# Kernel tuning notes

Measured on AMD Instinct MI355X. Metric: run time of the kernel, lower is better.

## Reference

```python
"""One inference step (prompt group + sample group) of a hybrid gated-parallel decoder trunk.

Per layer (post-norm, DeepNorm residual scaling, adaLN conditioning on c):
  x <- LN1(alpha*x + 0.5*g1*SwiGLU_1(x*(1+s1)+b1))            (macaron half-step FFN)
  u  = x*(1+s2)+b2
  x <- LN2(alpha*x + g2*W_out(sig(gA)*P_A(RG-LRU branch) + sig(gB)*P_B(chunk-gMLP branch)))
  x <- LN3(alpha*x + 0.5*g3*SwiGLU_2(x*(1+s3)+b3))            (macaron half-step FFN)
The two token mixers read the same modulated input u through ONE combined input projection
whose columns are split into [rnn_x | rnn_gate | gmlp_u | gmlp_v | gate_A | gate_B].

Inputs:
  x_prompt   (BATCH, SEQ, D_MODEL)          positions 0..SEQ-1
  x_sample   (DEC_BATCH, DEC_SEQ, D_MODEL)  positions PAST_LEN..PAST_LEN+DEC_SEQ-1
  state_conv (DEPTH, DEC_BATCH, CONV_W-1, D_RNN)  last 3 conv-input rows of the RG-LRU branch
  state_h    (DEPTH, DEC_BATCH, D_RNN)            RG-LRU hidden state after PAST_LEN tokens
  c_prompt   (BATCH, D_MODEL), c_sample (DEC_BATCH, D_MODEL)  conditioning vectors
  weights (leading DEPTH axis).
Outputs (tuple):
  y_prompt        (BATCH, SEQ, D_MODEL)
  y_sample        (DEC_BATCH, DEC_SEQ, D_MODEL)
  new_conv_prompt (DEPTH, BATCH, CONV_W-1, D_RNN)
  new_h_prompt    (DEPTH, BATCH, D_RNN)
  new_conv_sample (DEPTH, DEC_BATCH, CONV_W-1, D_RNN)
  new_h_sample    (DEPTH, DEC_BATCH, D_RNN)
  new_v_sample    (DEPTH, DEC_BATCH, DEC_SEQ, D_GMLP)  normalised v rows of the new chunk
"""
import jax, jax.numpy as jnp
from jax import lax

D_MODEL = 2048
BATCH = 4
SEQ = 2048
DEPTH = 1
DEC_BATCH = 128
DEC_SEQ = 4

D_RNN = D_MODEL // 2
RNN_BLOCKS = 16
RNN_BW = D_RNN // RNN_BLOCKS
CONV_W = 4
LRU_C = 8.0
D_GMLP = D_MODEL // 2
CHUNK = 128
GMLP_GROUPS = 8
GMLP_GW = D_GMLP // GMLP_GROUPS
D_FF = 5632
ALPHA = (2.0 * DEPTH) ** 0.25
BETA = (8.0 * DEPTH) ** -0.25
LN_EPS = 1e-5
N_MOD = 9
IN_COLS = 2 * D_RNN + 2 * D_GMLP + 2 * D_MODEL


def layer_norm(x, g, b):
    xf = x.astype(jnp.float32)
    mu = jnp.mean(xf, axis=-1, keepdims=True)
    var = jnp.mean(jnp.square(xf - mu), axis=-1, keepdims=True)
    y = (xf - mu) * lax.rsqrt(var + LN_EPS)
    return (y * g.astype(jnp.float32) + b.astype(jnp.float32)).astype(x.dtype)


def swiglu(u, w_gu, w_down):
    gv = u @ w_gu
    g, v = jnp.split(gv, 2, axis=-1)
    return (jax.nn.silu(g) * v) @ w_down


def causal_conv(xpad, w, b):
    T = xpad.shape[1] - CONV_W + 1
    out = b
    for k in range(CONV_W):
        out = out + xpad[:, k:k + T] * w[k]
    return out


def rg_lru(x, h0, wa, ba, wx, bx, lam, reset_first):
    B, T, _ = x.shape
    f32 = jnp.float32
    xf = x.astype(f32)
    xb = xf.reshape(B, T, RNN_BLOCKS, RNN_BW)
    r = jax.nn.sigmoid(jnp.einsum('btnd,nde->btne', xb, wa.astype(f32)).reshape(B, T, D_RNN) + ba.astype(f32))
    i = jax.nn.sigmoid(jnp.einsum('btnd,nde->btne', xb, wx.astype(f32)).reshape(B, T, D_RNN) + bx.astype(f32))
    log_a = -LRU_C * r * jax.nn.softplus(-lam.astype(f32))
    a = jnp.exp(log_a)
    mult = jnp.sqrt(-jnp.expm1(2.0 * log_a))
    if reset_first:
        mult = jnp.where((jnp.arange(T) == 0)[None, :, None], 1.0, mult)
    bt = mult * i * xf

    def step(h, ab):
        a_t, b_t = ab
        h = a_t * h + b_t
        return h, h

    hT, ys = lax.scan(step, h0.astype(f32), (jnp.swapaxes(a, 0, 1), jnp.swapaxes(bt, 0, 1)))
    return jnp.swapaxes(ys, 0, 1), hT


def chunk_spatial_mix(v, w_s, b_s):
    B, T, _ = v.shape
    n = min(T, CHUNK)
    mask = jnp.tril(jnp.ones((n, n), dtype=bool))
    w = jnp.where(mask[None], w_s[:, :n, :n], 0.0)
    vb = v.reshape(B, T // n, n, GMLP_GROUPS, GMLP_GW)
    s = jnp.einsum('gts,bcsgd->bctgd', w, vb) + jnp.transpose(b_s[:, :n])[None, None, :, :, None]
    return s.reshape(B, T, D_GMLP)


def token_mixing(u, conv_buf, h0, reset_first, p):
    proj = u @ p['w_in']
    o1 = D_RNN
    o2 = o1 + D_RNN
    o3 = o2 + D_GMLP
    o4 = o3 + D_GMLP
    o5 = o4 + D_MODEL
    xr, gr, gu, gv, ga, gb = (proj[..., :o1], proj[..., o1:o2], proj[..., o2:o3],
                              proj[..., o3:o4], proj[..., o4:o5], proj[..., o5:])
    xpad = jnp.concatenate([conv_buf.astype(xr.dtype), xr], axis=1)
    new_buf = xpad[:, -(CONV_W - 1):]
    xc = causal_conv(xpad, p['conv_w'], p['conv_b'])
    y_lru, hT = rg_lru(xc, h0, p['lru_wa'], p['lru_ba'], p['lru_wx'], p['lru_bx'], p['lru_lambda'], reset_first)
    y_a = (y_lru.astype(u.dtype) * jax.nn.gelu(gr)) @ p['w_pa']
    vn = layer_norm(gv, p['gmlp_ln_g'], p['gmlp_ln_b'])
    s = chunk_spatial_mix(vn, p['gmlp_ws'], p['gmlp_bs'])
    y_b = (gu * s) @ p['w_pb']
    m = jax.nn.sigmoid(ga) * y_a + jax.nn.sigmoid(gb) * y_b
    return m @ p['w_out'], new_buf, hT.astype(u.dtype), vn


def decoder_layer(x, c, conv_buf, h0, reset_first, p):
    mod = jax.nn.silu(c) @ p['w_ada'] + p['b_ada']
    mod = mod.reshape(c.shape[0], 1, N_MOD, D_MODEL)
    sh1, sc1, g1, sh2, sc2, g2, sh3, sc3, g3 = [mod[:, :, k] for k in range(N_MOD)]
    ln_g, ln_b = p['ln_g'], p['ln_b']
    u = x * (1.0 + sc1) + sh1
    x = layer_norm(ALPHA * x + 0.5 * g1 * swiglu(u, p['ffn1_w_gu'], p['ffn1_w_down']), ln_g[0], ln_b[0])
    u = x * (1.0 + sc2) + sh2
    mix, new_buf, hT, vn = token_mixing(u, conv_buf, h0, reset_first, p)
    x = layer_norm(ALPHA * x + g2 * mix, ln_g[1], ln_b[1])
    u = x * (1.0 + sc3) + sh3
    x = layer_norm(ALPHA * x + 0.5 * g3 * swiglu(u, p['ffn2_w_gu'], p['ffn2_w_down']), ln_g[2], ln_b[2])
    return x, new_buf, hT, vn


def setup_inputs(seed: int = 0) -> dict:
    key = jax.random.key(seed)
    ks = jax.random.split(key, 32)
    f32 = jnp.float32
    L = DEPTH

    def nrm(k, shape, scale):
        return jax.random.normal(k, shape, f32) * scale

    a8 = jax.random.uniform(ks[20], (L, D_RNN), f32, 0.9, 0.999)
    a = a8 ** (1.0 / LRU_C)
    lam = jnp.log(a) - jnp.log1p(-a)
    return {
        'x_prompt': nrm(ks[0], (BATCH, SEQ, D_MODEL), 1.0),
        'x_sample': nrm(ks[1], (DEC_BATCH, DEC_SEQ, D_MODEL), 1.0),
        'state_conv': nrm(ks[2], (L, DEC_BATCH, CONV_W - 1, D_RNN), 1.0),
        'state_h': nrm(ks[3], (L, DEC_BATCH, D_RNN), 0.5),
        'c_prompt': nrm(ks[4], (BATCH, D_MODEL), 1.0),
        'c_sample': nrm(ks[5], (DEC_BATCH, D_MODEL), 1.0),
        'w_ada': nrm(ks[6], (L, D_MODEL, N_MOD * D_MODEL), 0.5 * D_MODEL ** -0.5),
        'b_ada': nrm(ks[7], (L, N_MOD * D_MODEL), 0.02),
        'ffn1_w_gu': nrm(ks[8], (L, D_MODEL, 2 * D_FF), D_MODEL ** -0.5),
        'ffn1_w_down': nrm(ks[9], (L, D_FF, D_MODEL), BETA * D_FF ** -0.5),
        'ffn2_w_gu': nrm(ks[10], (L, D_MODEL, 2 * D_FF), D_MODEL ** -0.5),
        'ffn2_w_down': nrm(ks[11], (L, D_FF, D_MODEL), BETA * D_FF ** -0.5),
        'w_in': nrm(ks[12], (L, D_MODEL, IN_COLS), D_MODEL ** -0.5),
        'conv_w': nrm(ks[13], (L, CONV_W, D_RNN), CONV_W ** -0.5),
        'conv_b': nrm(ks[14], (L, D_RNN), 0.02),
        'lru_wa': nrm(ks[15], (L, RNN_BLOCKS, RNN_BW, RNN_BW), RNN_BW ** -0.5),
        'lru_ba': nrm(ks[16], (L, D_RNN), 0.02),
        'lru_wx': nrm(ks[17], (L, RNN_BLOCKS, RNN_BW, RNN_BW), RNN_BW ** -0.5),
        'lru_bx': nrm(ks[18], (L, D_RNN), 0.02),
        'lru_lambda': lam,
        'gmlp_ln_g': 1.0 + nrm(ks[21], (L, D_GMLP), 0.02),
        'gmlp_ln_b': nrm(ks[22], (L, D_GMLP), 0.02),
        'gmlp_ws': nrm(ks[23], (L, GMLP_GROUPS, CHUNK, CHUNK), CHUNK ** -0.5),
        'gmlp_bs': 1.0 + nrm(ks[24], (L, GMLP_GROUPS, CHUNK), 0.1),
        'w_pa': nrm(ks[25], (L, D_RNN, D_MODEL), D_RNN ** -0.5),
        'w_pb': nrm(ks[26], (L, D_GMLP, D_MODEL), D_GMLP ** -0.5),
        'w_out': nrm(ks[27], (L, D_MODEL, D_MODEL), BETA * D_MODEL ** -0.5),
        'ln_g': 1.0 + nrm(ks[28], (L, 3, D_MODEL), 0.02),
        'ln_b': nrm(ks[29], (L, 3, D_MODEL), 0.02),
    }


def reference(x_prompt, x_sample, state_conv, state_h, c_prompt, c_sample,
              w_ada, b_ada, ffn1_w_gu, ffn1_w_down, ffn2_w_gu, ffn2_w_down,
              w_in, conv_w, conv_b, lru_wa, lru_ba, lru_wx, lru_bx, lru_lambda,
              gmlp_ln_g, gmlp_ln_b, gmlp_ws, gmlp_bs, w_pa, w_pb, w_out, ln_g, ln_b):
    yp, ys = x_prompt, x_sample
    bp = x_prompt.shape[0]
    conv_p, h_p, conv_s, h_s, v_s = [], [], [], [], []
    for l in range(DEPTH):
        p = {
            'w_ada': w_ada[l], 'b_ada': b_ada[l],
            'ffn1_w_gu': ffn1_w_gu[l], 'ffn1_w_down': ffn1_w_down[l],
            'ffn2_w_gu': ffn2_w_gu[l], 'ffn2_w_down': ffn2_w_down[l],
            'w_in': w_in[l], 'conv_w': conv_w[l], 'conv_b': conv_b[l],
            'lru_wa': lru_wa[l], 'lru_ba': lru_ba[l], 'lru_wx': lru_wx[l], 'lru_bx': lru_bx[l],
            'lru_lambda': lru_lambda[l],
            'gmlp_ln_g': gmlp_ln_g[l], 'gmlp_ln_b': gmlp_ln_b[l],
            'gmlp_ws': gmlp_ws[l], 'gmlp_bs': gmlp_bs[l],
            'w_pa': w_pa[l], 'w_pb': w_pb[l], 'w_out': w_out[l],
            'ln_g': ln_g[l], 'ln_b': ln_b[l],
        }
        zero_buf = jnp.zeros((bp, CONV_W - 1, D_RNN), x_prompt.dtype)
        zero_h = jnp.zeros((bp, D_RNN), jnp.float32)
        yp, cbp, hbp, _ = decoder_layer(yp, c_prompt, zero_buf, zero_h, True, p)
        ys, cbs, hbs, vns = decoder_layer(ys, c_sample, state_conv[l], state_h[l], False, p)
        conv_p.append(cbp)
        h_p.append(hbp)
        conv_s.append(cbs)
        h_s.append(hbs)
        v_s.append(vns)
    return (yp, ys, jnp.stack(conv_p), jnp.stack(h_p), jnp.stack(conv_s), jnp.stack(h_s), jnp.stack(v_s))
```

## Files before the change

### kernel.hip

```cpp
#include <hip/hip_runtime.h>
#include <hip/hip_cooperative_groups.h>
#include <cstdio>
#include <cstdint>
namespace cg = cooperative_groups;

#define REPEAT_PH -1
#ifndef ONE_LAUNCH
#define ONE_LAUNCH 1
#endif

#define LAS __attribute__((address_space(3)))
typedef unsigned short bf16_t;
typedef short bf16x8 __attribute__((ext_vector_type(8)));
typedef float f32x4 __attribute__((ext_vector_type(4)));
typedef float f32x2 __attribute__((ext_vector_type(2)));
typedef unsigned u32x4 __attribute__((ext_vector_type(4)));
typedef unsigned u32x2 __attribute__((ext_vector_type(2)));

constexpr int DM = 2048, NP = 8192, NS = 512, MR = NP + NS, DFF = 5632, DR = 1024, INC = 8192, NMOD = 9 * DM;
constexpr int SEQ = 2048, NSEG = 32, SEGL = 64;
constexpr float ALPHA = 1.189207115002721f;
constexpr float LN_EPS = 1e-5f;
constexpr int NWAVES = 8;

// ... 147 lines not shown
#pragma unroll
                    for (int n = 0; n < 2; ++n) { const f32x4 xv = *(const f32x4*)(xrow + bj * HALF + n * 16); *(f32x4*)(orow + bj * HALF + n * 16) = xv * ALPHA + gv[bj][n] * acc[ai][bj][m][n]; }
                asm volatile("" ::: "memory"); }
    }
};
struct EpiMerge {
    static constexpr bool PERM = true, HAS_MID = true;
    const bf16_t* PROJ; bf16_t* O;
    __device__ __forceinline__ void mid(f32x4 (&acc)[2][2][4][2], const Unit& u, int wr, int wc, int fr, int fq) const {
        unsigned off = (unsigned)((u.pm * BM + wr * 64 + fr) * INC + u.pn * BM + wc * 32 + 8 * fq) * 2u;
        asm volatile("" : "+v"(off));
        const char* base = (const char*)PROJ;
#pragma unroll
        for (int ai = 0; ai < 2; ++ai) {
#pragma unroll
            for (int m = 0; m < 4; ++m) { const unsigned ro = off + (unsigned)((ai * HALF + m * 16) * INC * 2);
#pragma unroll
                for (int bj = 0; bj < 2; ++bj) { const u32x4 a = *(const u32x4*)(base + ro + (4096 + bj * HALF) * 2), b = *(const u32x4*)(base + ro + (6144 + bj * HALF) * 2);
#pragma unroll
                    for (int q = 0; q < 4; ++q) { const float a0 = fminf(fmaxf(bflo(a[q]), -30.f), 30.f), a1 = fminf(fmaxf(bfhi(a[q]), -30.f), 30.f), b0 = fminf(fmaxf(bflo(b[q]), -30.f), 30.f), b1 = fminf(fmaxf(bfhi(b[q]), -30.f), 30.f);
                        const float r0 = (1.0f + __expf(-b0)) * __builtin_amdgcn_rcpf(1.0f + __expf(-a0)), r1 = (1.0f + __expf(-b1)) * __builtin_amdgcn_rcpf(1.0f + __expf(-a1));
                        acc[ai][bj][m][q >> 1][(q & 1) * 2] *= r0; acc[ai][bj][m][q >> 1][(q & 1) * 2 + 1] *= r1; } } }
            asm volatile("" ::: "memory"); }
    }
    __device__ __forceinline__ void operator()(const f32x4 (&acc)[2][2][4][2], const Unit& u, int wr, int wc, int fr, int fq) const {
        const int row0 = u.pm * BM + wr * 64 + fr, col0 = u.pn * BM + wc * 32 + 8 * fq;
#pragma unroll
        for (int ai = 0; ai < 2; ++ai)
#pragma unroll
            for (int m = 0; m < 4; ++m) { const size_t row = (size_t)(row0 + ai * HALF + m * 16); const bf16_t* pr = PROJ + row * INC + 6144 + col0; bf16_t* orow = O + row * DM + col0;
#pragma unroll
                for (int bj = 0; bj < 2; ++bj) { const u32x4 b = *(const u32x4*)(pr + bj * HALF); u32x4 w;
#pragma unroll
                    for (int q = 0; q < 4; ++q) { const float b0 = fminf(fmaxf(bflo(b[q]), -30.f), 30.f), b1 = fminf(fmaxf(bfhi(b[q]), -30.f), 30.f);
                        w[q] = cvt_pk_bf16(acc[ai][bj][m][q >> 1][(q & 1) * 2] * sigmoid_fast(b0), acc[ai][bj][m][q >> 1][(q & 1) * 2 + 1] * sigmoid_fast(b1)); }
                    *(u32x4*)(orow + bj * HALF) = w; }
                asm volatile("" ::: "memory"); }
    }
};

template <class Epi, class Sched>
__device__ __forceinline__ void gemm_phase(LAS unsigned char* lds, const Gemm g, const Sched& S, const Epi& E) {
    int tid_ = threadIdx.x; asm volatile("" : "+v"(tid_));
    const int tid = tid_, wid = __builtin_amdgcn_readfirstlane(tid >> 6), lane = tid & 63, wr = wid >> 2, wc = wid & 3, fr = lane & 15, fq = lane >> 4;
    unsigned voffA[2], voffB[2];
#pragma unroll
    for (int i = 0; i < 2; ++i) { int R, C; stage_rc(tid * 16 + i * 8192, R, C); const int Rb = Epi::PERM ? ((R & ~31) + perm32(R & 31)) : R;
        voffA[i] = (unsigned)(R * g.lda + C) * 2u; voffB[i] = (unsigned)(Rb * g.ldb + C) * 2u; }
    const size_t kstep = (size_t)(BK * 2);
    const size_t hA = (size_t)HALF * g.lda * 2, hB = (size_t)HALF * g.ldb * 2;
    const unsigned ldsw = (unsigned)wid * 1024u;
    const int aoff = lds_byte(wr * 64 + fr, fq * 8), boff = lds_byte(wc * 32 + fr, fq * 8);
#define PG8_SA(b, h) (((b) * 2 + (h)) * HTB)
#define PG8_SB(b, h) ((4 + (b) * 2 + (h)) * HTB)
#define PG8_STAGE(bufoff, gbase, voff) do { _Pragma("unroll") for (int _i = 0; _i < 2; ++_i) \
        __builtin_amdgcn_global_load_lds((const unsigned*)((const char*)(gbase) + (voff)[_i]), (LAS unsigned*)(lds + (bufoff) + ldsw + _i * 8192), 16, 0, 0); } while (0)
#define PG8_LDA(dst, b, h) do { _Pragma("unroll") for (int m = 0; m < 4; ++m) _Pragma("unroll") for (int k = 0; k < 2; ++k) dst[m][k] = *(const LAS bf16x8*)(lds + PG8_SA(b, h) + aoff + m * 2048 + k * 1024); } while (0)
#define PG8_LDB(dst, b, h) do { _Pragma("unroll") for (int n = 0; n < 2; ++n) _Pragma("unroll") for (int k = 0; k < 2; ++k) dst[n][k] = *(const LAS bf16x8*)(lds + PG8_SB(b, h) + boff + n * 2048 + k * 1024); } while (0)
#define PG8_MMA(ai, bj, At, Bt) do { __builtin_amdgcn_s_setprio(1); _Pragma("unroll") for (int m = 0; m < 4; ++m) _Pragma("unroll") for (int n = 0; n < 2; ++n) _Pragma("unroll") for (int k = 0; k < 2; ++k) \
        acc[ai][bj][m][n] = __builtin_amdgcn_mfma_f32_16x16x32_bf16(Bt[n][k], At[m][k], acc[ai][bj][m][n], 0, 0, 0); __builtin_amdgcn_s_setprio(0); } while (0)
#define PG8_WAIT_V(n) asm volatile("s_waitcnt vmcnt(" #n ")" ::: "memory")
#define PG8_WAIT_L(n) asm volatile("s_waitcnt lgkmcnt(" #n ")" ::: "memory")
#define PG8_BAR __builtin_amdgcn_s_barrier()
#define PG8_SCHED __builtin_amdgcn_sched_barrier(0)
    Unit cur, nxt; int ui = 0;
    if (!S.next(0, cur)) return;
    f32x4 acc[2][2][4][2];
#pragma unroll
    for (int a = 0; a < 2; ++a)
#pragma unroll
        for (int b = 0; b < 2; ++b)
#pragma unroll
            for (int m = 0; m < 4; ++m)
#pragma unroll
                for (int n = 0; n < 2; ++n) acc[a][b][m][n] = (f32x4){0.f, 0.f, 0.f, 0.f};
    bf16x8 At[4][2], B0[2][2], B1[2][2];
    const char* cA = cur.a; const char* cB = cur.b;
    PG8_STAGE(PG8_SB(0, 0), cB, voffB); PG8_STAGE(PG8_SB(0, 1), cB + hB, voffB); PG8_STAGE(PG8_SA(0, 0), cA, voffA); PG8_STAGE(PG8_SA(0, 1), cA + hA, voffA);
    if (wr == 1) PG8_BAR;
    PG8_WAIT_V(2); PG8_BAR;
    PG8_STAGE(PG8_SB(1, 0), cB + kstep, voffB); PG8_STAGE(PG8_SA(1, 0), cA + kstep, voffA); PG8_STAGE(PG8_SB(1, 1), cB + hB + kstep, voffB);
    PG8_WAIT_V(6); PG8_BAR;
    for (;;) {
        const bool has_next = S.next(ui + 1, nxt);
        const char* nA = has_next ? nxt.a : cA; const char* nB = has_next ? nxt.b : cB;
        const int nt = cur.nt, tmid = nt >> 1;
        for (int t = 0; t < nt; t += 2) {
            const bool last = (t == nt - 2);
            const char* a1 = cA + (size_t)(t + 1) * kstep;
            const char* a2 = last ? nA : cA + (size_t)(t + 2) * kstep; const char* b2 = last ? nB : cB + (size_t)(t + 2) * kstep;
            const char* a3 = a2 + kstep; const char* b3 = b2 + kstep;
            if constexpr (Epi::HAS_MID) { if (t == tmid) E.mid(acc, cur, wr, wc, fr, fq); }
            PG8_LDB(B0, 0, 0); PG8_LDB(B1, 0, 1); PG8_SCHED; PG8_LDA(At, 0, 0); PG8_STAGE(PG8_SA(1, 1), a1 + hA, voffA);
            PG8_WAIT_V(8); PG8_WAIT_L(0); PG8_BAR; PG8_MMA(0, 0, At, B0); PG8_MMA(0, 1, At, B1); PG8_BAR; PG8_SCHED;
            PG8_LDA(At, 0, 1); PG8_STAGE(PG8_SB(0, 0), b2, voffB); PG8_STAGE(PG8_SB(0, 1), b2 + hB, voffB); PG8_STAGE(PG8_SA(0, 0), a2, voffA);
            PG8_WAIT_V(8); PG8_WAIT_L(0); PG8_BAR; PG8_MMA(1, 0, At, B0); PG8_MMA(1, 1, At, B1); PG8_BAR; PG8_SCHED;
            PG8_LDB(B0, 1, 0); PG8_LDB(B1, 1, 1); PG8_SCHED; PG8_LDA(At, 1, 0); PG8_STAGE(PG8_SA(0, 1), a2 + hA, voffA);
            PG8_WAIT_V(8); PG8_WAIT_L(0); PG8_BAR; PG8_MMA(0, 0, At, B0); PG8_MMA(0, 1, At, B1); PG8_BAR; PG8_SCHED;
            PG8_LDA(At, 1, 1); PG8_STAGE(PG8_SB(1, 0), b3, voffB); PG8_STAGE(PG8_SB(1, 1), b3 + hB, voffB); PG8_STAGE(PG8_SA(1, 0), a3, voffA);
            PG8_WAIT_V(8); PG8_WAIT_L(0); PG8_BAR; PG8_MMA(1, 0, At, B0); PG8_MMA(1, 1, At, B1); PG8_BAR; PG8_SCHED;
        }
        if (wr == 0) PG8_BAR;
        E(acc, cur, wr, wc, fr, fq);
        if (!has_next) break;
#pragma unroll
        for (int a = 0; a < 2; ++a)
#pragma unroll
            for (int b = 0; b < 2; ++b)
#pragma unroll
                for (int m = 0; m < 4; ++m)
#pragma unroll
                    for (int n = 0; n < 2; ++n) acc[a][b][m][n] = (f32x4){0.f, 0.f, 0.f, 0.f};
        cur = nxt; cA = nA; cB = nB; ++ui;
        if (wr == 1) PG8_BAR;
    }
    PG8_WAIT_V(0);
    PG8_BAR;
#undef PG8_SA
#undef PG8_SB
#undef PG8_STAGE
#undef PG8_LDA
#undef PG8_LDB
#undef PG8_MMA
#undef PG8_WAIT_V
#undef PG8_WAIT_L
#undef PG8_BAR
#undef PG8_SCHED
}
}

struct Args { const float* in[29]; float* out; unsigned char* ws; int ph_lo, ph_hi; };
enum { I_XP = 0, I_XS, I_SCONV, I_SH, I_CP, I_CS, I_WADA, I_BADA, I_F1GU, I_F1D, I_F2GU, I_F2D, I_WIN, I_CONVW, I_CONVB, I_LWA, I_LBA, I_LWX, I_LBX, I_LAM, I_GLNG, I_GLNB, I_GWS, I_GBS, I_WPA, I_WPB, I_WOUT, I_LNG, I_LNB };
constexpr int NPHASE = 15;

__device__ __forceinline__ void transpose_item(const float* W, int N, bf16_t* WT, int ldd, int koff, int mode, LAS float* scr, int item, int lane) {
    const int nblk = N / 32, kb = item / nblk, nb = item % nblk, k0 = 64 * kb, n0 = 32 * nb;
#pragma unroll 8
    for (int i = 0; i < 32; ++i) { const int kk = 2 * i + (lane >> 5); scr[kk * 33 + (lane & 31)] = W[(size_t)(k0 + kk) * N + n0 + (lane & 31)]; }
    LDS_WAIT(); asm volatile("" ::: "memory");
    int d0 = n0;
    if (mode == 1) { const int half = n0 >= DFF ? 1 : 0, jj = n0 - half * DFF; d0 = 256 * (jj >> 7) + 128 * half + (jj & 127); }
    const int c = lane & 7;
#pragma unroll
    for (int j = 0; j < 4; ++j) { const int n = (lane >> 3) + 8 * j; const LAS float* s = scr + (8 * c) * 33 + n;
        u32x4 o; o.x = pk2(s[0 * 33], s[1 * 33]); o.y = pk2(s[2 * 33], s[3 * 33]); o.z = pk2(s[4 * 33], s[5 * 33]); o.w = pk2(s[6 * 33], s[7 * 33]);
        *(u32x4*)(WT + (size_t)(d0 + n) * ldd + koff + k0 + 8 * c) = o; }
    LDS_WAIT(); asm volatile("" ::: "memory");
}


template <int MODE> __device__ __forceinline__ void lru_item(const Args& args, const bf16_t* PROJ, const bf16_t* WLRU, bf16_t* YAB, float* SEGA, float* SEGH, float* out, LAS unsigned char* wl, int it, int lane) {
    const int n = it & 15, e = lane, ch = n * 64 + e, fr = lane & 15, fq = lane >> 4;
    int b = 0, seg = 0, row0, b0 = 0;
    if (MODE == 2) { b0 = (it >> 4) * 16; row0 = NP + b0 * 4; } else { const int idx = it >> 4; b = idx >> 5; seg = idx & 31; row0 = b * SEQ + seg * SEGL; }
    LAS bf16_t* XA = (LAS bf16_t*)wl; LAS float* PR = (LAS float*)(wl + 2304); LAS float* PI = (LAS float*)(wl + 6400);
    bf16x8 wfa[4][2], wfx[4][2];
#pragma unroll
    for (int et = 0; et < 4; ++et)
#pragma unroll
        for (int kc = 0; kc < 2; ++kc) { wfa[et][kc] = *(const bf16x8*)(WLRU + ((size_t)(n * 64 + 16 * et + fr)) * 64 + 32 * kc + 8 * fq); wfx[et][kc] = *(const bf16x8*)(WLRU + ((size_t)((16 + n) * 64 + 16 * et + fr)) * 64 + 32 * kc + 8 * fq); }
    const float cw0 = args.in[I_CONVW][ch], cw1 = args.in[I_CONVW][DR + ch], cw2 = args.in[I_CONVW][2 * DR + ch], cw3 = args.in[I_CONVW][3 * DR + ch], cbv = args.in[I_CONVB][ch];
    const float ba = args.in[I_LBA][ch], bxv = args.in[I_LBX][ch];
    const float sp8 = -8.0f * log1pf(expf(-args.in[I_LAM][ch]));
    float x1 = 0.f, x2 = 0.f, x3 = 0.f, h = 0.f, P = 1.f;
    if (MODE != 2 && seg > 0) { x1 = bf2f(PROJ[(size_t)(row0 - 1) * INC + ch]); x2 = bf2f(PROJ[(size_t)(row0 - 2) * INC + ch]); x3 = bf2f(PROJ[(size_t)(row0 - 3) * INC + ch]); }
    if (MODE == 1) {
        for (int s = 0; s < seg; ++s) { const float a_ = SEGA[(size_t)(b * NSEG + s) * DR + ch], h_ = SEGH[(size_t)(b * NSEG + s) * DR + ch]; h = a_ * h + h_; }
    }
    for (int tile = 0; tile < 4; ++tile) {
        float xv[16], grv[16], xc[16];
#pragma unroll
        for (int t = 0; t < 16; ++t) { const size_t row = (size_t)(row0 + tile * 16 + t); xv[t] = bf2f(PROJ[row * INC + ch]); if (MODE != 0) grv[t] = bf2f(PROJ[row * INC + DR + ch]); }
#pragma unroll
        for (int t = 0; t < 16; ++t) {
            if (MODE == 2 && (t & 3) == 0) { const size_t bg = (size_t)(b0 + tile * 4 + (t >> 2)); x3 = args.in[I_SCONV][(bg * 3 + 0) * DR + ch]; x2 = args.in[I_SCONV][(bg * 3 + 1) * DR + ch]; x1 = args.in[I_SCONV][(bg * 3 + 2) * DR + ch]; }
            xc[t] = cbv + cw0 * x3 + cw1 * x2 + cw2 * x1 + cw3 * xv[t];
            x3 = x2; x2 = x1; x1 = xv[t];
            XA[t * 72 + e] = (bf16_t)f2bf(xc[t]); }
        LDS_WAIT();
        bf16x8 yf[2];
#pragma unroll
        for (int kc = 0; kc < 2; ++kc) yf[kc] = *(const LAS bf16x8*)(XA + fr * 72 + 32 * kc + 8 * fq);
#pragma unroll
        for (int et = 0; et < 4; ++et) { f32x4 dr = (f32x4){0.f, 0.f, 0.f, 0.f}, di = (f32x4){0.f, 0.f, 0.f, 0.f};
            dr = __builtin_amdgcn_mfma_f32_16x16x32_bf16(yf[0], wfa[et][0], dr, 0, 0, 0); dr = __builtin_amdgcn_mfma_f32_16x16x32_bf16(yf[1], wfa[et][1], dr, 0, 0, 0);
            di = __builtin_amdgcn_mfma_f32_16x16x32_bf16(yf[0], wfx[et][0], di, 0, 0, 0); di = __builtin_amdgcn_mfma_f32_16x16x32_bf16(yf[1], wfx[et][1], di, 0, 0, 0);
#pragma unroll
            for (int r = 0; r < 4; ++r) { PR[(4 * fq + r) * 64 + 16 * et + fr] = dr[r]; PI[(4 * fq + r) * 64 + 16 * et + fr] = di[r]; } }
        LDS_WAIT();
#pragma unroll
        for (int t = 0; t < 16; ++t) {
            const float pr = PR[t * 64 + e] + ba, pi = PI[t * 64 + e] + bxv;
            const float rg = sigmoid_fast(pr), ig = sigmoid_fast(pi);
            const float la = sp8 * rg, a = __expf(la), x = 2.0f * la;
            const float em = -x * (1.0f + x * (0.5f + x * (0.16666667f + x * (0.041666668f + x * (0.0083333338f + x * 0.0013888889f)))));
            float mult = sqrtf(em);
            if (MODE != 2 && seg == 0 && tile == 0 && t == 0) mult = 1.0f;
            if (MODE == 2 && (t & 3) == 0) h = args.in[I_SH][(size_t)(b0 + tile * 4 + (t >> 2)) * DR + ch];
            h = a * h + mult * ig * xc[t];
            if (MODE == 0) P *= a;
            if (MODE != 0) { const size_t row = (size_t)(row0 + tile * 16 + t); YAB[row * DM + ch] = (bf16_t)f2bf(h * gelu_tanh(grv[t])); }
            if (MODE == 2) { const size_t bg = (size_t)(b0 + tile * 4 + (t >> 2)); if ((t & 3) == 3) out[O_HS + bg * DR + ch] = h; if ((t & 3) != 0) out[O_CS + (bg * 3 + (t & 3) - 1) * DR + ch] = xv[t]; }
            if (MODE == 1 && seg == NSEG - 1 && tile == 3) { if (t == 15) out[O_HP + (size_t)b * DR + ch] = h; if (t >= 13) out[O_CP + ((size_t)b * 3 + (t - 13)) * DR + ch] = xv[t]; }
        }
        LDS_WAIT();
    }
    if (MODE == 0) { SEGA[(size_t)(b * NSEG + seg) * DR + ch] = P; SEGH[(size_t)(b * NSEG + seg) * DR + ch] = h; }
}

template <int KIND> __device__ __forceinline__ void phase_body(const Args& args, const int ph, LAS unsigned char* lds) {

    int tid_ = threadIdx.x; asm volatile("" : "+v"(tid_));
    const int tid = tid_, lane = tid & 63, wave = __builtin_amdgcn_readfirstlane(tid >> 6);
    int bx_ = blockIdx.x; asm volatile("" : "+s"(bx_));
    const int G = gridDim.x, bx = bx_;
    const int gw = bx * NWAVES + wave, NGW = G * NWAVES;
    unsigned char* ws = args.ws; asm volatile("" : "+s"(ws));
    bf16_t* W1GU = (bf16_t*)(ws + OFF_W1GU); bf16_t* W1D = (bf16_t*)(ws + OFF_W1D); bf16_t* W2GU = (bf16_t*)(ws + OFF_W2GU); bf16_t* W2D = (bf16_t*)(ws + OFF_W2D);
    bf16_t* WIN = (bf16_t*)(ws + OFF_WIN); bf16_t* WPAB = (bf16_t*)(ws + OFF_WPAB); bf16_t* WOUT = (bf16_t*)(ws + OFF_WOUT); bf16_t* WADA = (bf16_t*)(ws + OFF_WADA);
    bf16_t* SC = (bf16_t*)(ws + OFF_SC); float* MOD = (float*)(ws + OFF_MOD); bf16_t* U = (bf16_t*)(ws + OFF_U); bf16_t* YAB = (bf16_t*)(ws + OFF_YAB);
    float* X = (float*)(ws + OFF_X); bf16_t* HP = (bf16_t*)(ws + OFF_HP); float* HL = (float*)(ws + OFF_HL); float* PP = (float*)(ws + OFF_PP);
    float* SEGA = (float*)(ws + OFF_SEG); float* SEGH = SEGA + 4 * NSEG * DR;
    float* out = args.out;

        if constexpr (KIND == 0) {
            LAS float* scr = (LAS float*)(lds + wave * 16384);
            constexpr int I_ADA = 32 * (NMOD / 32), I_GU = 32 * (2 * DFF / 32), I_D = (DFF / 64) * (DM / 32), I_IN = 32 * (INC / 32), I_PA = (DR / 64) * (DM / 32), I_OUT = 32 * (DM / 32);
            constexpr int NIT = I_ADA + 2 * I_GU + 2 * I_D + I_IN + 2 * I_PA + I_OUT;
            for (int it = gw; it < NIT; it += NGW) {
                int r = it;
                if (r < I_ADA) { transpose_item(args.in[I_WADA], NMOD, WADA, DM, 0, 0, scr, r, lane); continue; } r -= I_ADA;
                if (r < I_GU) { transpose_item(args.in[I_F1GU], 2 * DFF, W1GU, DM, 0, 1, scr, r, lane); continue; } r -= I_GU;
                if (r < I_D) { transpose_item(args.in[I_F1D], DM, W1D, DFF, 0, 0, scr, r, lane); continue; } r -= I_D;
                if (r < I_IN) { transpose_item(args.in[I_WIN], INC, WIN, DM, 0, 0, scr, r, lane); continue; } r -= I_IN;
                if (r < I_PA) { transpose_item(args.in[I_WPA], DM, WPAB, DM, 0, 0, scr, r, lane); continue; } r -= I_PA;
                if (r < I_PA) { transpose_item(args.in[I_WPB], DM, WPAB, DM, DR, 0, scr, r, lane); continue; } r -= I_PA;
                if (r < I_OUT) { transpose_item(args.in[I_WOUT], DM, WOUT, DM, 0, 0, scr, r, lane); continue; } r -= I_OUT;
                if (r < I_GU) { transpose_item(args.in[I_F2GU], 2 * DFF, W2GU, DM, 0, 1, scr, r, lane); continue; } r -= I_GU;
                transpose_item(args.in[I_F2D], DM, W2D, DFF, 0, 0, scr, r, lane);
            }
            for (int i = bx * 512 + tid; i < 256 * DM / 2; i += G * 512) { const int row = i / (DM / 2), c2 = (i % (DM / 2)) * 2;
                float v0 = 0.f, v1 = 0.f;
                if (row < 132) { const float* cp = row < 4 ? args.in[I_CP] + (size_t)row * DM : args.in[I_CS] + (size_t)(row - 4) * DM; const float a = cp[c2], b = cp[c2 + 1]; v0 = a / (1.0f + expf(-a)); v1 = b / (1.0f + expf(-b)); }
                ((unsigned*)SC)[i] = pk2(v0, v1); }
            for (int i = bx * 512 + tid; i < 2 * 16 * 64 * 64; i += G * 512) { const int gate = i >> 16, n = (i >> 12) & 15, e = (i >> 6) & 63, d = i & 63;
                ((bf16_t*)(ws + OFF_WLRU))[i] = (bf16_t)f2bf(args.in[gate ? I_LWX : I_LWA][(size_t)n * 4096 + d * 64 + e]); }
        }
        if constexpr (KIND == 1) {
            pg8::Gemm g{DM, DM}; pg8::TileSched S; S.init(SC, WADA, DM, DM, 256, NMOD, DM, G, bx);
            pg8::EpiF32 E{MOD, NMOD, args.in[I_BADA]};
            pg8::gemm_phase<pg8::EpiF32, pg8::TileSched>(lds, g, S, E);
        }
        if constexpr (KIND == 2) {
            for (int r = gw; r < MR; r += NGW) {
                const float* xr = r < NP ? args.in[I_XP] + (size_t)r * DM : args.in[I_XS] + (size_t)(r - NP) * DM;
                const float* md = MOD + (size_t)modrow(r) * NMOD;
#pragma unroll
                for (int j = 0; j < 8; ++j) { const int c = lane * 4 + 256 * j; const f32x4 x = *(const f32x4*)(xr + c), sh = *(const f32x4*)(md + c), sc = *(const f32x4*)(md + DM + c);
                    const f32x4 u = x * (1.0f + sc) + sh; u32x2 w; w.x = pk2(u[0], u[1]); w.y = pk2(u[2], u[3]); *(u32x2*)(U + (size_t)r * DM + c) = w; }
            }
        }
        if constexpr (KIND == 3) {
            pg8::Gemm g{DM, DM}; pg8::TileSched S; S.init(U, ph == 3 ? W1GU : W2GU, DM, DM, MR, 2 * DFF, DM, G, bx);
            pg8::EpiSwiglu E{HP};
            pg8::gemm_phase<pg8::EpiSwiglu, pg8::TileSched>(lds, g, S, E);
        }
        if constexpr (KIND == 4) {
            const int Kd = ph == 10 ? DM : DFF;
            pg8::Gemm g{Kd, Kd}; pg8::TileSched S; S.init(ph == 10 ? U : HP, ph == 4 ? W1D : (ph == 10 ? WOUT : W2D), Kd, Kd, NP, DM, Kd, G, bx);
            S.s_pm0 = NP / 256; S.s_nM = NS / 256; S.s_splits = ph == 10 ? 8 : 11; S.s_nt = ph == 10 ? 4 : 8;
            pg8::EpiResid E{ph == 4 ? args.in[I_XP] : X, ph == 4 ? args.in[I_XS] : X + (size_t)NP * DM, X, MOD, ph == 4 ? 2 : (ph == 10 ? 5 : 8), ph == 10 ? 1.0f : 0.5f, (float*)(ws + OFF_WADA)};
            pg8::gemm_phase<pg8::EpiResid, pg8::TileSched>(lds, g, S, E);
        }
        if constexpr (KIND == 5) {
            const int li = ph == 5 ? 0 : (ph == 11 ? 1 : 2);
            const float* lg = args.in[I_LNG] + li * DM; const float* lb = args.in[I_LNB] + li * DM;
            float* dst = ph == 14 ? out + O_Y : X;
            for (int r = gw; r < MR; r += NGW) {
                const float* xr = X + (size_t)r * DM; f32x4 v[8]; float s = 0.f;
                if (r < NP) {
#pragma unroll
                    for (int j = 0; j < 8; ++j) v[j] = *(const f32x4*)(xr + lane * 4 + 256 * j);
                } else {
                    const float* xsrc = li == 0 ? args.in[I_XS] + (size_t)(r - NP) * DM : xr;
                    const float* gt = MOD + (size_t)modrow(r) * NMOD + (3 * li + 2) * DM; const float coef = li == 1 ? 1.0f : 0.5f; const int nsl = li == 1 ? 8 : 11;
                    const float* pt = (const float*)(ws + OFF_WADA) + (size_t)(r - NP) * DM;
#pragma unroll
                    for (int j = 0; j < 8; ++j) { const int c = lane * 4 + 256 * j; f32x4 a = *(const f32x4*)(pt + c);
                        for (int k = 1; k < nsl; ++k) a += *(const f32x4*)(pt + (size_t)k * NS * DM + c);
                        v[j] = *(const f32x4*)(xsrc + c) * ALPHA + *(const f32x4*)(gt + c) * coef * a; }
                }
#pragma unroll
                for (int j = 0; j < 8; ++j) s += (v[j][0] + v[j][1]) + (v[j][2] + v[j][3]);
                const float mean = wave_sum(s) * (1.0f / DM); float q = 0.f;
#pragma unroll
                for (int j = 0; j < 8; ++j) { v[j] = v[j] - mean; q += (v[j][0] * v[j][0] + v[j][1] * v[j][1]) + (v[j][2] * v[j][2] + v[j][3] * v[j][3]); }
                const float rstd = 1.0f / sqrtf(wave_sum(q) * (1.0f / DM) + LN_EPS);
                const float* md = MOD + (size_t)modrow(r) * NMOD + (3 * (li + 1)) * DM;
#pragma unroll
                for (int j = 0; j < 8; ++j) { const int c = lane * 4 + 256 * j; const f32x4 y = v[j] * rstd * *(const f32x4*)(lg + c) + *(const f32x4*)(lb + c);
                    *(f32x4*)(dst + (size_t)r * DM + c) = y;
                    if (ph != 14) { const f32x4 sh = *(const f32x4*)(md + c), sc = *(const f32x4*)(md + DM + c); const f32x4 u = y * (1.0f + sc) + sh; u32x2 w; w.x = pk2(u[0], u[1]); w.y = pk2(u[2], u[3]); *(u32x2*)(U + (size_t)r * DM + c) = w; } }
            }
        }
        if constexpr (KIND == 6) {
            pg8::Gemm g{DM, DM}; pg8::TileSched S; S.init(U, WIN, DM, DM, MR, INC, DM, G, bx);
            pg8::EpiBf16 E{HP, INC};
            pg8::gemm_phase<pg8::EpiBf16, pg8::TileSched>(lds, g, S, E);
        }
        if constexpr (KIND == 7) {
            const bf16_t* PROJ = HP; const bf16_t* WLRU = (const bf16_t*)(ws + OFF_WLRU);
            for (int it = gw; it < 2048 * 16 / 16 + 128; it += NGW) {
                if (it < 2048) lru_item<0>(args, PROJ, WLRU, YAB, SEGA, SEGH, out, lds + wave * 10496, it, lane);
                else lru_item<2>(args, PROJ, WLRU, YAB, SEGA, SEGH, out, lds + wave * 10496, it - 2048, lane);
            }
            __syncthreads();
            {
                LAS bf16_t* VN = (LAS bf16_t*)lds;
                LAS bf16_t* WT = (LAS bf16_t*)(lds + 34816);
                LAS float* st = (LAS float*)(lds + 69632);
                const float* lg = args.in[I_GLNG]; const float* lb = args.in[I_GLNB];
                const int fr = lane & 15, fq = lane >> 4;
                int g_loaded = -1;
                for (int it = bx; it < 512; it += G) {
                    const int g = it & 7, pc = it >> 3, b = pc >> 4, c = pc & 15, row0 = b * SEQ + c * 128;
                    __syncthreads();
                    if (g != g_loaded) { g_loaded = g;
                        for (int i = tid; i < 128 * 32; i += 512) { const int t = i >> 5, s4 = (i & 31) * 4; const f32x4 w = *(const f32x4*)(args.in[I_GWS] + (size_t)g * 16384 + t * 128 + s4);
                            u32x2 o; o.x = pk2(s4 + 0 <= t ? w[0] : 0.f, s4 + 1 <= t ? w[1] : 0.f); o.y = pk2(s4 + 2 <= t ? w[2] : 0.f, s4 + 3 <= t ? w[3] : 0.f); *(LAS u32x2*)(WT + t * 136 + s4) = o; } }
                    for (int k = 0; k < 16; ++k) { const int tt = wave * 16 + k; const bf16_t* gvp = PROJ + (size_t)(row0 + tt) * INC + 3072;
                        const u32x4 p0 = *(const u32x4*)(gvp + lane * 8), p1 = *(const u32x4*)(gvp + 512 + lane * 8); float s = 0.f, q = 0.f;
#pragma unroll
                        for (int j = 0; j < 4; ++j) { const float a0 = bflo(p0[j]), a1 = bfhi(p0[j]), a2 = bflo(p1[j]), a3 = bfhi(p1[j]); s += (a0 + a1) + (a2 + a3); q += (a0 * a0 + a1 * a1) + (a2 * a2 + a3 * a3); }
#pragma unroll
                        for (int o = 1; o < 64; o <<= 1) { s += __shfl_xor(s, o); q += __shfl_xor(q, o); }
                        const float mean = s * (1.0f / DR), var = fmaxf(q * (1.0f / DR) - mean * mean, 0.f);
                        if (lane == 0) { st[tt * 2] = mean; st[tt * 2 + 1] = 1.0f / sqrtf(var + LN_EPS); } }
                    __syncthreads();
#pragma unroll
                    for (int i = 0; i < 4; ++i) { const int task = tid + 512 * i, s = task >> 4, dc = task & 15, chn = g * 128 + dc * 8;
                        const u32x4 p = *(const u32x4*)(PROJ + (size_t)(row0 + s) * INC + 3072 + chn); const float mean = st[s * 2], rstd = st[s * 2 + 1];
                        const f32x4 g0 = *(const f32x4*)(lg + chn), g1 = *(const f32x4*)(lg + chn + 4), b0v = *(const f32x4*)(lb + chn), b1v = *(const f32x4*)(lb + chn + 4);
                        u32x4 o; o.x = pk2((bflo(p[0]) - mean) * rstd * g0[0] + b0v[0], (bfhi(p[0]) - mean) * rstd * g0[1] + b0v[1]); o.y = pk2((bflo(p[1]) - mean) * rstd * g0[2] + b0v[2], (bfhi(p[1]) - mean) * rstd * g0[3] + b0v[3]);
                        o.z = pk2((bflo(p[2]) - mean) * rstd * g1[0] + b1v[0], (bfhi(p[2]) - mean) * rstd * g1[1] + b1v[1]); o.w = pk2((bflo(p[3]) - mean) * rstd * g1[2] + b1v[2], (bfhi(p[3]) - mean) * rstd * g1[3] + b1v[3]);
                        *(LAS u32x4*)(VN + s * 136 + dc * 8) = o; }
                    __syncthreads();
                    bf16x8 vf[4];
#pragma unroll
                    for (int kc = 0; kc < 4; ++kc) { short tmp[8];
#pragma unroll
                        for (int j = 0; j < 8; ++j) tmp[j] = (short)VN[(32 * kc + 8 * fq + j) * 136 + 16 * wave + fr];
                        vf[kc] = (bf16x8){tmp[0], tmp[1], tmp[2], tmp[3], tmp[4], tmp[5], tmp[6], tmp[7]}; }
#pragma unroll
                    for (int tt = 0; tt < 8; ++tt) { f32x4 acc = (f32x4){0.f, 0.f, 0.f, 0.f};
#pragma unroll
                        for (int kc = 0; kc <= (16 * tt + 15) / 32; ++kc) { const bf16x8 wf = *(const LAS bf16x8*)(WT + (16 * tt + fr) * 136 + 32 * kc + 8 * fq); acc = __builtin_amdgcn_mfma_f32_16x16x32_bf16(vf[kc], wf, acc, 0, 0, 0); }
                        const int t = 16 * tt + fr, col = g * 128 + 16 * wave + 4 * fq; const size_t row = (size_t)(row0 + t);
                        const float bsv = args.in[I_GBS][g * 128 + t]; const u32x2 gu = *(const u32x2*)(PROJ + row * INC + 2048 + col);
                        u32x2 o; o.x = pk2(bflo(gu.x) * (acc[0] + bsv), bfhi(gu.x) * (acc[1] + bsv)); o.y = pk2(bflo(gu.y) * (acc[2] + bsv), bfhi(gu.y) * (acc[3] + bsv));
                        *(u32x2*)(YAB + row * DM + DR + col) = o; }
                }
            }
            for (int bg = gw; bg < 128; bg += NGW) {
                float vnv[4][16];
#pragma unroll
                for (int t = 0; t < 4; ++t) { const bf16_t* gvp = PROJ + (size_t)(NP + bg * 4 + t) * INC + 3072;
                    const u32x4 p0 = *(const u32x4*)(gvp + lane * 8), p1 = *(const u32x4*)(gvp + 512 + lane * 8);
#pragma unroll
                    for (int q = 0; q < 4; ++q) { vnv[t][2 * q] = bflo(p0[q]); vnv[t][2 * q + 1] = bfhi(p0[q]); vnv[t][8 + 2 * q] = bflo(p1[q]); vnv[t][8 + 2 * q + 1] = bfhi(p1[q]); }
                    float s = 0.f;
#pragma unroll
                    for (int q = 0; q < 16; ++q) s += vnv[t][q];
                    const float mean = wave_sum(s) * (1.0f / DR); float qq = 0.f;
#pragma unroll
                    for (int q = 0; q < 16; ++q) { const float d = vnv[t][q] - mean; qq += d * d; }
                    const float rstd = 1.0f / sqrtf(wave_sum(qq) * (1.0f / DR) + LN_EPS);
#pragma unroll
                    for (int q = 0; q < 16; ++q) { const int chn = (q >> 3) * 512 + lane * 8 + (q & 7); vnv[t][q] = (vnv[t][q] - mean) * rstd * args.in[I_GLNG][chn] + args.in[I_GLNB][chn]; }
                    float* vo = out + O_VS + (size_t)(bg * 4 + t) * DR;
#pragma unroll
                    for (int j = 0; j < 2; ++j) { *(f32x4*)(vo + j * 512 + lane * 8) = (f32x4){vnv[t][j * 8 + 0], vnv[t][j * 8 + 1], vnv[t][j * 8 + 2], vnv[t][j * 8 + 3]};
                        *(f32x4*)(vo + j * 512 + lane * 8 + 4) = (f32x4){vnv[t][j * 8 + 4], vnv[t][j * 8 + 5], vnv[t][j * 8 + 6], vnv[t][j * 8 + 7]}; }
                }
#pragma unroll
                for (int j = 0; j < 2; ++j) { const int g = (lane >> 4) + 4 * j; const float* wg = args.in[I_GWS] + (size_t)g * 16384; const float* bsg = args.in[I_GBS] + g * 128;
#pragma unroll
                    for (int t = 0; t < 4; ++t) { const size_t row = (size_t)NP + bg * 4 + t; const u32x4 gu = *(const u32x4*)(PROJ + row * INC + 2048 + j * 512 + lane * 8); float o[8];
#pragma unroll
                        for (int q = 0; q < 8; ++q) { float acc = bsg[t];
#pragma unroll
                            for (int s = 0; s < 4; ++s) if (s <= t) acc += wg[t * 128 + s] * vnv[s][j * 8 + q];
                            const float guv = (q & 1) ? bfhi(gu[q >> 1]) : bflo(gu[q >> 1]); o[q] = guv * acc; }
                        u32x4 w; w.x = pk2(o[0], o[1]); w.y = pk2(o[2], o[3]); w.z = pk2(o[4], o[5]); w.w = pk2(o[6], o[7]);
                        *(u32x4*)(YAB + row * DM + DR + j * 512 + lane * 8) = w; } }
            }
        }
        if constexpr (KIND == 8) {
            const bf16_t* PROJ = HP; const bf16_t* WLRU = (const bf16_t*)(ws + OFF_WLRU);
            for (int it = gw; it < 2048; it += NGW) lru_item<1>(args, PROJ, WLRU, YAB, SEGA, SEGH, out, lds + wave * 10496, it, lane);
        }
        if constexpr (KIND == 9) {
            pg8::Gemm g{DM, DM}; pg8::TileSched S; S.init(YAB, WPAB, DM, DM, MR, DM, DM, G, bx);
            pg8::EpiMerge E{HP, U};
            pg8::gemm_phase<pg8::EpiMerge, pg8::TileSched>(lds, g, S, E);
        }
}

__global__ void __launch_bounds__(NWAVES * 64, 2) fwd(Args args) {
    extern __shared__ __attribute__((aligned(16))) unsigned char lds_raw[];
    LAS unsigned char* lds = (LAS unsigned char*)lds_raw;
    cg::grid_group grid = cg::this_grid();
    for (int ph_ = args.ph_lo; ph_ < args.ph_hi + (REPEAT_PH >= 0 ? 1 : 0); ++ph_) {
        const int ph = (REPEAT_PH >= 0 && ph_ > REPEAT_PH) ? ph_ - 1 : ph_;
        switch (ph) {
        case 0: phase_body<0>(args, ph, lds); break;
        case 1: phase_body<1>(args, ph, lds); break;
        case 2: phase_body<2>(args, ph, lds); break;
        case 3: case 12: phase_body<3>(args, ph, lds); break;
        case 4: case 10: case 13: phase_body<4>(args, ph, lds); break;
        case 5: case 11: case 14: phase_body<5>(args, ph, lds); break;
        case 6: phase_body<6>(args, ph, lds); break;
        case 7: phase_body<7>(args, ph, lds); break;
        case 8: phase_body<8>(args, ph, lds); break;
        case 9: phase_body<9>(args, ph, lds); break;
        default: break;
        }
        if (ph_ + 1 < args.ph_hi + (REPEAT_PH >= 0 ? 1 : 0)) grid.sync();
    }
}


#ifdef DIAG_KINDS
template <int KIND> __global__ void __launch_bounds__(NWAVES * 64, 2) diag(Args args) {
    extern __shared__ __attribute__((aligned(16))) unsigned char lds_raw[];
    phase_body<KIND>(args, args.ph_lo, (LAS unsigned char*)lds_raw);
}
template __global__ void diag<0>(Args); template __global__ void diag<1>(Args); template __global__ void diag<2>(Args); template __global__ void diag<3>(Args); template __global__ void diag<4>(Args);
template __global__ void diag<5>(Args); template __global__ void diag<6>(Args); template __global__ void diag<7>(Args); template __global__ void diag<8>(Args); template __global__ void diag<9>(Args);
#endif
extern "C" void kernel_launch(void* const* d_in, const int* in_sizes, int n_in, void* d_out, int out_size, void* d_ws, size_t ws_size, hipStream_t stream) {
    static int grid = 0;
    if (grid == 0) {
        if (n_in != 29 || ws_size < WS_END) { fprintf(stderr, "kernel_launch: need 29 inputs and %zu bytes of ws; got %d, %zu\n", (size_t)WS_END, n_in, ws_size); grid = -1; return; }
        int dev = 0, cus = 0, per_cu = 0;
        hipGetDevice(&dev); hipDeviceGetAttribute(&cus, hipDeviceAttributeMultiprocessorCount, dev);
        if (hipFuncSetAttribute((const void*)fwd, hipFuncAttributeMaxDynamicSharedMemorySize, LDS_BYTES) != hipSuccess) { fprintf(stderr, "kernel_launch: hipFuncSetAttribute failed\n"); grid = -1; return; }
        if (hipOccupancyMaxActiveBlocksPerMultiprocessor(&per_cu, (const void*)fwd, NWAVES * 64, LDS_BYTES) != hipSuccess || per_cu < 1) { fprintf(stderr, "kernel_launch: occupancy query says %d\n", per_cu); per_cu = 1; }
        (void)hipGetLastError();
        grid = cus;
    }
    if (grid < 0) return;
    Args a{};
    for (int i = 0; i < 29; ++i) a.in[i] = (const float*)d_in[i];
    a.out = (float*)d_out; a.ws = (unsigned char*)d_ws;
#if ONE_LAUNCH
    a.ph_lo = 0; a.ph_hi = NPHASE;
    { void* kargs[] = {&a}; hipError_t e = hipLaunchCooperativeKernel((const void*)fwd, dim3(grid), dim3(NWAVES * 64), kargs, LDS_BYTES, stream);
      if (e != hipSuccess) fprintf(stderr, "cooperative launch failed: %s (grid %d)\n", hipGetErrorString(e), grid); }
#else
    for (int ph = 0; ph < NPHASE; ++ph) { a.ph_lo = ph; a.ph_hi = ph + 1; void* kargs[] = {&a};
        hipError_t e = hipLaunchCooperativeKernel((const void*)fwd, dim3(grid), dim3(NWAVES * 64), kargs, LDS_BYTES, stream);
        if (e != hipSuccess) { fprintf(stderr, "cooperative launch %d failed: %s (grid %d)\n", ph, hipGetErrorString(e), grid); break; } }
#endif
}
```

Measured before the change: 2.419 ms.

## Prefetch LRU tiles, batch segment-state loads, split decode LRU into finer items

In the RG-LRU phase, the next 16-row tile of projection inputs is now loaded into registers while the current tile is processed, and the cross-segment carry loads are batched eight at a time, so memory latency can overlap. Decode-mode LRU work items now cover 4 batches instead of 16 (512 items instead of 128) and run in their own loop with a staggered start, which spreads the small decode work over more waves. The gMLP row-statistics loop issues eight rows' loads and shuffle reductions together instead of one row at a time, adding ILP. These changes raise register pressure, and the finer decode split reloads the per-item weight fragments more often.

```diff
diff --git a/kernel.hip b/kernel.hip
--- a/kernel.hip
+++ b/kernel.hip
@@ -323,7 +323,7 @@
 template <int MODE> __device__ __forceinline__ void lru_item(const Args& args, const bf16_t* PROJ, const bf16_t* WLRU, bf16_t* YAB, float* SEGA, float* SEGH, float* out, LAS unsigned char* wl, int it, int lane) {
     const int n = it & 15, e = lane, ch = n * 64 + e, fr = lane & 15, fq = lane >> 4;
     int b = 0, seg = 0, row0, b0 = 0;
-    if (MODE == 2) { b0 = (it >> 4) * 16; row0 = NP + b0 * 4; } else { const int idx = it >> 4; b = idx >> 5; seg = idx & 31; row0 = b * SEQ + seg * SEGL; }
+    if (MODE == 2) { b0 = (it >> 4) * 4; row0 = NP + b0 * 4; } else { const int idx = it >> 4; b = idx >> 5; seg = idx & 31; row0 = b * SEQ + seg * SEGL; }
     LAS bf16_t* XA = (LAS bf16_t*)wl; LAS float* PR = (LAS float*)(wl + 2304); LAS float* PI = (LAS float*)(wl + 6400);
     bf16x8 wfa[4][2], wfx[4][2];
 #pragma unroll
@@ -336,12 +336,23 @@
     float x1 = 0.f, x2 = 0.f, x3 = 0.f, h = 0.f, P = 1.f;
     if (MODE != 2 && seg > 0) { x1 = bf2f(PROJ[(size_t)(row0 - 1) * INC + ch]); x2 = bf2f(PROJ[(size_t)(row0 - 2) * INC + ch]); x3 = bf2f(PROJ[(size_t)(row0 - 3) * INC + ch]); }
     if (MODE == 1) {
-        for (int s = 0; s < seg; ++s) { const float a_ = SEGA[(size_t)(b * NSEG + s) * DR + ch], h_ = SEGH[(size_t)(b * NSEG + s) * DR + ch]; h = a_ * h + h_; }
-    }
-    for (int tile = 0; tile < 4; ++tile) {
+        for (int s0 = 0; s0 < seg; s0 += 8) { float av[8], hv[8];
+#pragma unroll
+            for (int j = 0; j < 8; ++j) { const int s = s0 + j < seg ? s0 + j : seg - 1; av[j] = SEGA[(size_t)(b * NSEG + s) * DR + ch]; hv[j] = SEGH[(size_t)(b * NSEG + s) * DR + ch]; }
+#pragma unroll
+            for (int j = 0; j < 8; ++j) if (s0 + j < seg) h = av[j] * h + hv[j]; }
+    }
+    constexpr int NTILE = MODE == 2 ? 1 : 4;
+    bf16_t xn[16], gn[16];
+#pragma unroll
+    for (int t = 0; t < 16; ++t) { const size_t row = (size_t)(row0 + t); xn[t] = PROJ[row * INC + ch]; if (MODE != 0) gn[t] = PROJ[row * INC + DR + ch]; }
+    for (int tile = 0; tile < NTILE; ++tile) {
         float xv[16], grv[16], xc[16];
 #pragma unroll
-        for (int t = 0; t < 16; ++t) { const size_t row = (size_t)(row0 + tile * 16 + t); xv[t] = bf2f(PROJ[row * INC + ch]); if (MODE != 0) grv[t] = bf2f(PROJ[row * INC + DR + ch]); }
+        for (int t = 0; t < 16; ++t) { xv[t] = bf2f(xn[t]); if (MODE != 0) grv[t] = bf2f(gn[t]); }
+        if (tile + 1 < NTILE) {
+#pragma unroll
+            for (int t = 0; t < 16; ++t) { const size_t row = (size_t)(row0 + (tile + 1) * 16 + t); xn[t] = PROJ[row * INC + ch]; if (MODE != 0) gn[t] = PROJ[row * INC + DR + ch]; } }
 #pragma unroll
         for (int t = 0; t < 16; ++t) {
             if (MODE == 2 && (t & 3) == 0) { const size_t bg = (size_t)(b0 + tile * 4 + (t >> 2)); x3 = args.in[I_SCONV][(bg * 3 + 0) * DR + ch]; x2 = args.in[I_SCONV][(bg * 3 + 1) * DR + ch]; x1 = args.in[I_SCONV][(bg * 3 + 2) * DR + ch]; }
@@ -481,10 +492,8 @@
         }
         if constexpr (KIND == 7) {
             const bf16_t* PROJ = HP; const bf16_t* WLRU = (const bf16_t*)(ws + OFF_WLRU);
-            for (int it = gw; it < 2048 * 16 / 16 + 128; it += NGW) {
-                if (it < 2048) lru_item<0>(args, PROJ, WLRU, YAB, SEGA, SEGH, out, lds + wave * 10496, it, lane);
-                else lru_item<2>(args, PROJ, WLRU, YAB, SEGA, SEGH, out, lds + wave * 10496, it - 2048, lane);
-            }
+            for (int it = gw; it < 2048; it += NGW) lru_item<0>(args, PROJ, WLRU, YAB, SEGA, SEGH, out, lds + wave * 10496, it, lane);
+            for (int it = (gw * 4) % NGW + (gw * 4) / NGW; it < 512; it += NGW) lru_item<2>(args, PROJ, WLRU, YAB, SEGA, SEGH, out, lds + wave * 10496, it, lane);
             __syncthreads();
             {
                 LAS bf16_t* VN = (LAS bf16_t*)lds;
@@ -499,14 +508,21 @@
                     if (g != g_loaded) { g_loaded = g;
                         for (int i = tid; i < 128 * 32; i += 512) { const int t = i >> 5, s4 = (i & 31) * 4; const f32x4 w = *(const f32x4*)(args.in[I_GWS] + (size_t)g * 16384 + t * 128 + s4);
                             u32x2 o; o.x = pk2(s4 + 0 <= t ? w[0] : 0.f, s4 + 1 <= t ? w[1] : 0.f); o.y = pk2(s4 + 2 <= t ? w[2] : 0.f, s4 + 3 <= t ? w[3] : 0.f); *(LAS u32x2*)(WT + t * 136 + s4) = o; } }
-                    for (int k = 0; k < 16; ++k) { const int tt = wave * 16 + k; const bf16_t* gvp = PROJ + (size_t)(row0 + tt) * INC + 3072;
-                        const u32x4 p0 = *(const u32x4*)(gvp + lane * 8), p1 = *(const u32x4*)(gvp + 512 + lane * 8); float s = 0.f, q = 0.f;
-#pragma unroll
-                        for (int j = 0; j < 4; ++j) { const float a0 = bflo(p0[j]), a1 = bfhi(p0[j]), a2 = bflo(p1[j]), a3 = bfhi(p1[j]); s += (a0 + a1) + (a2 + a3); q += (a0 * a0 + a1 * a1) + (a2 * a2 + a3 * a3); }
-#pragma unroll
-                        for (int o = 1; o < 64; o <<= 1) { s += __shfl_xor(s, o); q += __shfl_xor(q, o); }
-                        const float mean = s * (1.0f / DR), var = fmaxf(q * (1.0f / DR) - mean * mean, 0.f);
-                        if (lane == 0) { st[tt * 2] = mean; st[tt * 2 + 1] = 1.0f / sqrtf(var + LN_EPS); } }
+                    for (int k0 = 0; k0 < 16; k0 += 8) { u32x4 p0[8], p1[8];
+#pragma unroll
+                        for (int k = 0; k < 8; ++k) { const bf16_t* gvp = PROJ + (size_t)(row0 + wave * 16 + k0 + k) * INC + 3072; p0[k] = *(const u32x4*)(gvp + lane * 8); p1[k] = *(const u32x4*)(gvp + 512 + lane * 8); }
+                        float s[8], q[8];
+#pragma unroll
+                        for (int k = 0; k < 8; ++k) { s[k] = 0.f; q[k] = 0.f;
+#pragma unroll
+                            for (int j = 0; j < 4; ++j) { const float a0 = bflo(p0[k][j]), a1 = bfhi(p0[k][j]), a2 = bflo(p1[k][j]), a3 = bfhi(p1[k][j]); s[k] += (a0 + a1) + (a2 + a3); q[k] += (a0 * a0 + a1 * a1) + (a2 * a2 + a3 * a3); } }
+#pragma unroll
+                        for (int o = 1; o < 64; o <<= 1) {
+#pragma unroll
+                            for (int k = 0; k < 8; ++k) { s[k] += __shfl_xor(s[k], o); q[k] += __shfl_xor(q[k], o); } }
+#pragma unroll
+                        for (int k = 0; k < 8; ++k) { const int tt = wave * 16 + k0 + k; const float mean = s[k] * (1.0f / DR), var = fmaxf(q[k] * (1.0f / DR) - mean * mean, 0.f);
+                            if (lane == 0) { st[tt * 2] = mean; st[tt * 2 + 1] = 1.0f / sqrtf(var + LN_EPS); } } }
                     __syncthreads();
 #pragma unroll
                     for (int i = 0; i < 4; ++i) { const int task = tid + 512 * i, s = task >> 4, dc = task & 15, chn = g * 128 + dc * 8;
```

After: 2.341 ms. 1.03x faster.
